# Performance work log

Hardware: AMD Instinct MI355X
Metric: run time of the kernel (lower is better)

Reference implementation:

```python
import math
import jax, jax.numpy as jnp
from jax import lax

D_MODEL = 1024
BATCH = 8
SEQ = 4096
DEPTH = 2

GRID_W = 64
CTX_LEN = 256

RET_HEADS = 4
RET_DK = 128
RET_DV = 256
RET_CHUNK = 128
RET_QK = RET_HEADS * RET_DK
RET_V = RET_HEADS * RET_DV

GLA_HEADS = 4
GLA_DK = 128
GLA_DV = 256
GLA_RANK = 16
GLA_CHUNK = 64
GLA_LOGIT_NORM = 16.0
GLA_QK = GLA_HEADS * GLA_DK
GLA_V = GLA_HEADS * GLA_DV

ROPE_BASE = 10000.0
EPS = 1e-6

IN_SPLITS = (RET_QK, RET_QK, RET_V, RET_V, GLA_QK, GLA_QK, GLA_V, GLA_V, GLA_RANK, D_MODEL, D_MODEL)
IN_WIDTH = 2 * RET_QK + 2 * RET_V + 2 * GLA_QK + 2 * GLA_V + GLA_RANK + 2 * D_MODEL


def rms_norm(x, gain):
    xf = x.astype(jnp.float32)
    y = xf * lax.rsqrt(jnp.mean(xf * xf, axis=-1, keepdims=True) + EPS)
    return (y * gain.astype(jnp.float32)).astype(x.dtype)


def modulation(cvec, w_ada, b_ada):
    m = jax.nn.silu(cvec) @ w_ada + b_ada
    return jnp.split(m, 3, axis=-1)


def split_columns(p):
    idx, acc = [], 0
    for w in IN_SPLITS[:-1]:
        acc += w
        idx.append(acc)
    return jnp.split(p, idx, axis=-1)


def to_heads(t, n_heads):
    b, l, w = t.shape
    return t.reshape(b, l, n_heads, w // n_heads).transpose(0, 2, 1, 3)


def from_heads(t):
    b, h, l, d = t.shape
    return t.transpose(0, 2, 1, 3).reshape(b, l, h * d)


def flip(t):
    return jnp.flip(t, axis=2)


def axial_rotary(rows):
    r_idx, c_idx = jnp.meshgrid(jnp.arange(rows), jnp.arange(GRID_W), indexing="ij")
    r_idx = r_idx.reshape(-1).astype(jnp.float32)
    c_idx = c_idx.reshape(-1).astype(jnp.float32)
    n_freq = RET_DK // 4
    inv_freq = ROPE_BASE ** (-jnp.arange(n_freq, dtype=jnp.float32) / n_freq)
    ang_r = r_idx[:, None] * inv_freq
    ang_c = c_idx[:, None] * inv_freq
    ang = jnp.stack([ang_r, ang_r, ang_c, ang_c], axis=1).reshape(-1, RET_DK)
    return jnp.cos(ang), jnp.sin(ang)


def apply_rotary(t, cos, sin):
    tr = t.reshape(*t.shape[:-1], 2, 2, RET_DK // 4)
    rot = jnp.concatenate([-tr[..., 1:, :], tr[..., :1, :]], axis=-2).reshape(t.shape)
    return t * cos + rot * sin


def retention_chunked(q, k, v, log_gamma, state0, strict):
    b, nh, seq, dk = q.shape
    dv = v.shape[-1]
    n = seq // RET_CHUNK
    qc = q.reshape(b, nh, n, RET_CHUNK, dk)
    kc = k.reshape(b, nh, n, RET_CHUNK, dk)
    vc = v.reshape(b, nh, n, RET_CHUNK, dv)
    pos = jnp.arange(RET_CHUNK, dtype=jnp.float32)
    diff = pos[:, None] - pos[None, :]
    keep = (diff > 0) if strict else (diff >= 0)
    decay = jnp.where(keep, jnp.exp(log_gamma[:, None, None] * jnp.where(keep, diff, 0.0)), 0.0)
    scores = jnp.einsum("bhnid,bhnjd->bhnij", qc, kc) * decay[None, :, None]
    intra = jnp.einsum("bhnij,bhnje->bhnie", scores, vc)
    lgv = log_gamma[None, :, None, None, None]
    k_dec = kc * jnp.exp(lgv * (RET_CHUNK - 1.0 - pos)[:, None])
    kv_chunk = jnp.einsum("bhncd,bhnce->bhnde", k_dec, vc)
    gamma_chunk = jnp.exp(log_gamma * RET_CHUNK)[None, :, None, None]

    def step(s, kv):
        return gamma_chunk * s + kv, s

    s_final, s_prev = lax.scan(step, state0, jnp.moveaxis(kv_chunk, 2, 0))
    s_prev = jnp.moveaxis(s_prev, 0, 2)
    q_dec = qc * jnp.exp(lgv * (pos + 1.0)[:, None])
    inter = jnp.einsum("bhncd,bhnde->bhnce", q_dec, s_prev)
    return (intra + inter).reshape(b, nh, seq, dv), s_final


def gla_chunked(q, k, v, log_a, state0, strict):
    b, nh, seq, dk = q.shape
    dv = v.shape[-1]
    n = seq // GLA_CHUNK
    qc = q.reshape(b, nh, n, GLA_CHUNK, dk)
    kc = k.reshape(b, nh, n, GLA_CHUNK, dk)
    vc = v.reshape(b, nh, n, GLA_CHUNK, dv)
    g = jnp.cumsum(log_a.reshape(b, nh, n, GLA_CHUNK, dk), axis=3)
    g_ref = g[:, :, :, GLA_CHUNK // 2 - 1:GLA_CHUNK // 2, :]
    g_last = g[:, :, :, -1:, :]
    q_rel = qc * jnp.exp(g - g_ref)
    k_rel = kc * jnp.exp(g_ref - g)
    pos = jnp.arange(GLA_CHUNK)
    keep = (pos[:, None] > pos[None, :]) if strict else (pos[:, None] >= pos[None, :])
    scores = jnp.where(keep, jnp.einsum("bhnid,bhnjd->bhnij", q_rel, k_rel), 0.0)
    intra = jnp.einsum("bhnij,bhnje->bhnie", scores, vc)
    kv_chunk = jnp.einsum("bhncd,bhnce->bhnde", kc * jnp.exp(g_last - g), vc)
    chunk_decay = jnp.exp(g_last[:, :, :, 0, :])

    def step(s, inp):
        a, kv = inp
        return a[..., None] * s + kv, s

    s_final, s_prev = lax.scan(step, state0, (jnp.moveaxis(chunk_decay, 2, 0), jnp.moveaxis(kv_chunk, 2, 0)))
    s_prev = jnp.moveaxis(s_prev, 0, 2)
    inter = jnp.einsum("bhncd,bhnde->bhnce", qc * jnp.exp(g), s_prev)
    return (intra + inter).reshape(b, nh, seq, dv), s_final


def gla_log_decay(z, w_up, b_up):
    logit = (z @ w_up + b_up).astype(jnp.float32)
    return to_heads(jax.nn.log_sigmoid(logit) / GLA_LOGIT_NORM, GLA_HEADS)


def token_mixers(u, w_in, ret_decay, gla_w_up, gla_b_up, rotary, init_states):
    p = u @ w_in
    rq, rk, rv, rg, gq, gk, gv, gg, glr, ma, mb = split_columns(p)
    s_rf0, s_rb0, s_gf0, s_gb0 = init_states
    rq = to_heads(rq, RET_HEADS) * RET_DK ** -0.5
    rk = to_heads(rk, RET_HEADS)
    if rotary is not None:
        cos, sin = rotary
        rq = apply_rotary(rq, cos, sin)
        rk = apply_rotary(rk, cos, sin)
    rv = to_heads(rv, RET_HEADS)
    log_gamma = jnp.log1p(-jnp.exp(ret_decay.astype(jnp.float32)))
    ret_f, s_rf = retention_chunked(rq, rk, rv, log_gamma[0], s_rf0, False)
    ret_b, s_rb = retention_chunked(flip(rq), flip(rk), flip(rv), log_gamma[1], s_rb0, True)
    ret = ret_f + flip(ret_b)
    gq = to_heads(gq, GLA_HEADS) * GLA_DK ** -0.5
    gk = to_heads(gk, GLA_HEADS)
    gv = to_heads(gv, GLA_HEADS)
    log_a_f = gla_log_decay(glr, gla_w_up[0], gla_b_up[0])
    log_a_b = gla_log_decay(glr, gla_w_up[1], gla_b_up[1])
    gla_f, s_gf = gla_chunked(gq, gk, gv, log_a_f, s_gf0, False)
    gla_b, s_gb = gla_chunked(flip(gq), flip(gk), flip(gv), flip(log_a_b), s_gb0, True)
    gla = gla_f + flip(gla_b)
    return (ret, gla, rg, gg, ma, mb), (s_rf, s_rb, s_gf, s_gb)


def head_group_norm(o, gain):
    of = o.astype(jnp.float32)
    mu = jnp.mean(of, axis=-1, keepdims=True)
    var = jnp.mean(jnp.square(of - mu), axis=-1, keepdims=True)
    return from_heads((of - mu) * lax.rsqrt(var + EPS)) * gain.astype(jnp.float32)


def head_rms_norm(o, gain):
    of = o.astype(jnp.float32)
    y = of * lax.rsqrt(jnp.mean(of * of, axis=-1, keepdims=True) + EPS)
    return from_heads(y) * gain.astype(jnp.float32)


def merge_branches(parts, ret_norm_gain, gla_norm_gain, w_branch_ret, w_branch_gla, w_out):
    ret, gla, rg, gg, ma, mb = parts
    dtype = rg.dtype
    y_ret = (head_group_norm(ret, ret_norm_gain).astype(dtype) * jax.nn.silu(rg)) @ w_branch_ret
    y_gla = (head_rms_norm(gla, gla_norm_gain).astype(dtype) * jax.nn.silu(gg)) @ w_branch_gla
    merged = jax.nn.sigmoid(ma) * y_ret + jax.nn.sigmoid(mb) * y_gla
    return merged @ w_out


def setup_inputs(seed: int = 0) -> dict:
    key = jax.random.key(seed)
    ks = jax.random.split(key, 18)

    def normal(k, shape, scale):
        return scale * jax.random.normal(k, shape, jnp.float32)

    ret_decay_base = -math.log(2.0) * (5.0 + jnp.arange(RET_HEADS, dtype=jnp.float32))
    return {
        "x": normal(ks[0], (BATCH, SEQ, D_MODEL), 1.0),
        "c": normal(ks[1], (BATCH, D_MODEL), 1.0),
        "ctx": normal(ks[2], (BATCH, CTX_LEN, D_MODEL), 1.0),
        "c_ctx": normal(ks[3], (D_MODEL,), 1.0),
        "norm_gain": 1.0 + normal(ks[4], (DEPTH, D_MODEL), 0.1),
        "w_ada": normal(ks[5], (DEPTH, D_MODEL, 3 * D_MODEL), 0.5 * D_MODEL ** -0.5),
        "b_ada": normal(ks[6], (DEPTH, 3 * D_MODEL), 0.02),
        "w_in": normal(ks[7], (DEPTH, D_MODEL, IN_WIDTH), D_MODEL ** -0.5),
        "ret_decay": ret_decay_base + normal(ks[8], (DEPTH, 2, RET_HEADS), 0.05),
        "gla_w_up": normal(ks[9], (DEPTH, 2, GLA_RANK, GLA_QK), GLA_RANK ** -0.5),
        "gla_b_up": normal(ks[10], (DEPTH, 2, GLA_QK), 0.1),
        "ret_norm_gain": 1.0 + normal(ks[11], (DEPTH, RET_V), 0.1),
        "gla_norm_gain": 1.0 + normal(ks[12], (DEPTH, GLA_V), 0.1),
        "w_branch_ret": normal(ks[13], (DEPTH, RET_V, D_MODEL), RET_V ** -0.5),
        "w_branch_gla": normal(ks[14], (DEPTH, GLA_V, D_MODEL), GLA_V ** -0.5),
        "w_out": normal(ks[15], (DEPTH, D_MODEL, D_MODEL), D_MODEL ** -0.5),
        "final_norm_gain": 1.0 + normal(ks[16], (D_MODEL,), 0.1),
    }


def reference(x, c, ctx, c_ctx, norm_gain, w_ada, b_ada, w_in, ret_decay, gla_w_up, gla_b_up,
              ret_norm_gain, gla_norm_gain, w_branch_ret, w_branch_gla, w_out, final_norm_gain):
    batch, n_latent = x.shape[0], x.shape[1]
    rows = n_latent // GRID_W
    rotary = axial_rotary(rows)
    zero_states = (
        jnp.zeros((batch, RET_HEADS, RET_DK, RET_DV), jnp.float32),
        jnp.zeros((batch, RET_HEADS, RET_DK, RET_DV), jnp.float32),
        jnp.zeros((batch, GLA_HEADS, GLA_DK, GLA_DV), jnp.float32),
        jnp.zeros((batch, GLA_HEADS, GLA_DK, GLA_DV), jnp.float32),
    )
    h_lat, h_ctx = x, ctx
    for l in range(DEPTH):
        shift_x, scale_x, gate_x = modulation(c, w_ada[l], b_ada[l])
        shift_c, scale_c, gate_c = modulation(c_ctx, w_ada[l], b_ada[l])
        u_ctx = rms_norm(h_ctx, norm_gain[l]) * (1.0 + scale_c) + shift_c
        ctx_parts, ctx_states = token_mixers(u_ctx, w_in[l], ret_decay[l], gla_w_up[l], gla_b_up[l],
                                             None, zero_states)
        u_lat = rms_norm(h_lat, norm_gain[l]) * (1.0 + scale_x[:, None, :]) + shift_x[:, None, :]
        lat_parts, _ = token_mixers(u_lat, w_in[l], ret_decay[l], gla_w_up[l], gla_b_up[l],
                                    rotary, ctx_states)
        h_lat = h_lat + gate_x[:, None, :] * merge_branches(
            lat_parts, ret_norm_gain[l], gla_norm_gain[l], w_branch_ret[l], w_branch_gla[l], w_out[l])
        if l < DEPTH - 1:
            h_ctx = h_ctx + gate_c * merge_branches(
                ctx_parts, ret_norm_gain[l], gla_norm_gain[l], w_branch_ret[l], w_branch_gla[l], w_out[l])
    return rms_norm(h_lat, final_norm_gain)
```

## Files before the change

kernel.hip:

```cpp
#include <hip/hip_runtime.h>
#include <hip/hip_cooperative_groups.h>
#include <cstdio>
namespace cg = cooperative_groups;

typedef unsigned short u16;
using bf16x8 = __attribute__((ext_vector_type(8))) short;
using bf16x4 = __attribute__((ext_vector_type(4))) short;
using f32x4  = __attribute__((ext_vector_type(4))) float;

#define NTHREADS 512
#define DM 1024
#define NB 8
#define SEQL 4096
#define CTXL 256
#define MLAT 32768
#define MCTX 2048
#define MTOT 34816
#define INW 8208

#define OFF_S    0ull
#define OFF_RG   (OFF_S   + (size_t)MTOT * 4096 * 2)
#define OFF_U    (OFF_RG  + (size_t)MTOT * 2048 * 2)
#define OFF_WT   (OFF_U   + (size_t)MTOT * 1024 * 2)
#define WT_ROWS  11392
#define OFF_GLR  (OFF_WT  + (size_t)WT_ROWS * 1024 * 2)
#define OFF_HCTX (OFF_GLR + (size_t)MTOT * 16 * 4)
#define OFF_MOD  (OFF_HCTX+ (size_t)MCTX * 1024 * 4)
#define OFF_ROT  (OFF_MOD + (size_t)2 * 9 * 3072 * 4)
#define OFF_BAR  (OFF_ROT + (size_t)64 * 32 * 2 * 4)
#define OFF_END  (OFF_BAR + 256)

#define WT_SCAN 0
#define WT_GATE 4224
#define WT_BRR  8320
#define WT_BRG  9344
#define WT_OUT  10368

#define LDS_BYTES 161792
#define SCAN_GB   80896

struct Params {
  const float* x; const float* c; const float* ctx; const float* c_ctx;
  const float* norm_gain; const float* w_ada; const float* b_ada; const float* w_in;
  const float* ret_decay; const float* gla_w_up; const float* gla_b_up;
  const float* ret_norm_gain; const float* gla_norm_gain;
  const float* w_br_ret; const float* w_br_gla; const float* w_out; const float* final_gain;
  float* out; char* ws;
};

__device__ __forceinline__ u16 f2bf(float f) {
  __bf16 h = (__bf16)f;
  return *(u16*)&h;
}
__device__ __forceinline__ float bf2f(u16 h) { return __uint_as_float(((unsigned)h) << 16); }
__device__ __forceinline__ float sigmoidf_(float x) { return __builtin_amdgcn_rcpf(1.f + __expf(-x)); }
__device__ __forceinline__ float siluf_(float x) { return x * __builtin_amdgcn_rcpf(1.f + __expf(-x)); }

__device__ __forceinline__ int opaque_tid() { int t = threadIdx.x; asm volatile("" : "+v"(t)); return t; }

__device__ __forceinline__ float wave_sum(float v) {
#pragma unroll
  for (int o = 32; o > 0; o >>= 1) v += __shfl_xor(v, o, 64);
  return v;
}

__device__ __forceinline__ const float* wt_src(const Params& p, int l, int n, int& ld) {
  if (n < WT_GATE) {
    int tile = n >> 7, cc = n & 127;
    int col;
    if (tile < 8) {
      int d = (cc & 64) | ((cc & 16) << 1) | ((cc & 32) >> 1) | (cc & 15);
      col = tile * 128 + d;
    } else if (tile < 16) col = 1024 + (tile - 8) * 128 + cc;
    else if (tile < 24) col = 3072 + (tile - 16) * 128 + cc;
    else if (tile < 32) col = 4096 + (tile - 24) * 128 + cc;
    else { if (cc >= 16) { ld = 0; return nullptr; } col = 6144 + cc; }
    ld = INW; return p.w_in + (size_t)l * DM * INW + col;
  } else if (n < WT_BRR) {
    int g = n - WT_GATE; int col;
    if (g < 1024) col = 2048 + g;
    else if (g < 2048) col = 5120 + (g - 1024);
    else if (g < 3072) col = 6160 + (g - 2048);
    else col = 7184 + (g - 3072);
    ld = INW; return p.w_in + (size_t)l * DM * INW + col;
  } else if (n < WT_BRG) { ld = DM; return p.w_br_ret + (size_t)l * DM * DM + (n - WT_BRR); }
  else if (n < WT_OUT)   { ld = DM; return p.w_br_gla + (size_t)l * DM * DM + (n - WT_BRG); }
  else                   { ld = DM; return p.w_out    + (size_t)l * DM * DM + (n - WT_OUT); }
}

#define WT_UNITS (178 * 4)
__device__ __forceinline__ void wt_unit(const Params& p, int l, int unit, char* smem) {
  float* tile = (float*)smem;
  int nb = unit >> 2, kg = unit & 3;
  int tid = opaque_tid();
  int n0 = nb * 64, kbase = kg * 256;
  float v[4][8];
  {
    int nl = tid & 63, kq = tid >> 6;
    int ld; const float* src = wt_src(p, l, n0 + nl, ld);
#pragma unroll
    for (int q = 0; q < 4; ++q)
#pragma unroll
      for (int i = 0; i < 8; ++i) v[q][i] = src ? src[(size_t)(kbase + q * 64 + kq + 8 * i) * ld] : 0.f;
  }
  u16* wt = (u16*)(p.ws + OFF_WT);
#pragma unroll
  for (int q = 0; q < 4; ++q) {
    __syncthreads();
    {
      int nl = tid & 63, kq = tid >> 6;
#pragma unroll
      for (int i = 0; i < 8; ++i) tile[(kq + 8 * i) * 65 + nl] = v[q][i];
    }
    __syncthreads();
    {
      int nl = tid >> 3, kq = tid & 7;
      bf16x8 o;
#pragma unroll
      for (int j = 0; j < 8; ++j) o[j] = (short)f2bf(tile[(kq * 8 + j) * 65 + nl]);
      *(bf16x8*)(wt + (size_t)(n0 + nl) * 1024 + kbase + q * 64 + kq * 8) = o;
    }
  }
  __syncthreads();
}

__device__ __forceinline__ void mod_unit(const Params& p, int unit, char* smem) {
  float* sc = (float*)smem;
  float* red = sc + 9 * 1024;
  int l = unit / 48, jb = unit % 48;
  int tid = opaque_tid();
  for (int i = tid; i < 9 * 1024; i += NTHREADS) {
    int r = i >> 10, k = i & 1023;
    float v = (r < 8) ? p.c[r * 1024 + k] : p.c_ctx[k];
    sc[i] = siluf_(v);
  }
  __syncthreads();
  int jl = tid & 63, kg = tid >> 6;
  int j = jb * 64 + jl;
  float acc[9];
#pragma unroll
  for (int r = 0; r < 9; ++r) acc[r] = 0.f;
  const float* w = p.w_ada + (size_t)l * DM * 3072 + j;
#pragma unroll 16
  for (int k = kg * 128; k < kg * 128 + 128; ++k) {
    float wv = w[(size_t)k * 3072];
#pragma unroll
    for (int r = 0; r < 9; ++r) acc[r] += sc[r * 1024 + k] * wv;
  }
#pragma unroll
  for (int r = 0; r < 9; ++r) red[(kg * 9 + r) * 64 + jl] = acc[r];
  __syncthreads();
  float* mod = (float*)(p.ws + OFF_MOD);
  for (int i = tid; i < 9 * 64; i += NTHREADS) {
    int r = i >> 6, jj = i & 63;
    float s = 0.f;
#pragma unroll
    for (int g = 0; g < 8; ++g) s += red[(g * 9 + r) * 64 + jj];
    mod[((size_t)l * 9 + r) * 3072 + jb * 64 + jj] = s + p.b_ada[l * 3072 + jb * 64 + jj];
  }
  __syncthreads();
}

__device__ __forceinline__ void rot_unit(const Params& p) {
  float* rot = (float*)(p.ws + OFF_ROT);
  for (int i = opaque_tid(); i < 64 * 32; i += NTHREADS) {
    int pos = i >> 5, f = i & 31;
    float inv = exp2f(-(float)f * (13.287712379549449f / 32.f));
    float ang = (float)pos * inv;
    rot[i * 2] = __cosf(ang);
    rot[i * 2 + 1] = __sinf(ang);
  }
}

__device__ __forceinline__ void phase_u(const Params& p, int l) {
  const int tid = opaque_tid(); int wave = tid >> 6, lane = tid & 63;
  const float* mod = (const float*)(p.ws + OFF_MOD) + (size_t)l * 9 * 3072;
  const float* gain = p.norm_gain + l * DM;
  u16* U = (u16*)(p.ws + OFF_U);
  for (int row = (blockIdx.x * 8 + wave) * 4; row < MTOT; row += gridDim.x * 32) {
    const float* h; int r;
    if (row < MLAT) { h = (l == 0 ? p.x : p.out) + (size_t)row * DM; r = row >> 12; }
    else { int cr = row - MLAT; h = (l == 0 ? p.ctx : (const float*)(p.ws + OFF_HCTX)) + (size_t)cr * DM; r = 8; }
    float4 v[4][4]; float ss[4];
#pragma unroll
    for (int q = 0; q < 4; ++q) {
      ss[q] = 0.f;
#pragma unroll
      for (int i = 0; i < 4; ++i) v[q][i] = *(const float4*)(h + q * DM + i * 256 + lane * 4);
    }
#pragma unroll
    for (int q = 0; q < 4; ++q) {
#pragma unroll
      for (int i = 0; i < 4; ++i) ss[q] += v[q][i].x * v[q][i].x + v[q][i].y * v[q][i].y + v[q][i].z * v[q][i].z + v[q][i].w * v[q][i].w;
      ss[q] = rsqrtf(wave_sum(ss[q]) * (1.f / 1024.f) + 1e-6f);
    }
    const float* sh = mod + r * 3072;
#pragma unroll
    for (int i = 0; i < 4; ++i) {
      int cidx = i * 256 + lane * 4;
      float4 g = *(const float4*)(gain + cidx);
      float4 s = *(const float4*)(sh + cidx);
      float4 sc = *(const float4*)(sh + 1024 + cidx);
      g.x *= (1.f + sc.x); g.y *= (1.f + sc.y); g.z *= (1.f + sc.z); g.w *= (1.f + sc.w);
#pragma unroll
      for (int q = 0; q < 4; ++q) {
        bf16x4 o;
        o[0] = (short)f2bf(v[q][i].x * ss[q] * g.x + s.x);
        o[1] = (short)f2bf(v[q][i].y * ss[q] * g.y + s.y);
        o[2] = (short)f2bf(v[q][i].z * ss[q] * g.z + s.z);
        o[3] = (short)f2bf(v[q][i].w * ss[q] * g.w + s.w);
        *(bf16x4*)(U + (size_t)(row + q) * DM + cidx) = o;
      }
    }
  }
}

__device__ __forceinline__ void phase_final(const Params& p) {
  const int tid = opaque_tid(); int wave = tid >> 6, lane = tid & 63;
  for (int row = (blockIdx.x * 8 + wave) * 4; row < MLAT; row += gridDim.x * 32) {
    float* h = p.out + (size_t)row * DM;
    float4 v[4][4]; float ss[4];
#pragma unroll
    for (int q = 0; q < 4; ++q) {
      ss[q] = 0.f;
#pragma unroll
      for (int i = 0; i < 4; ++i) v[q][i] = *(const float4*)(h + q * DM + i * 256 + lane * 4);
    }
#pragma unroll
    for (int q = 0; q < 4; ++q) {
#pragma unroll
      for (int i = 0; i < 4; ++i) ss[q] += v[q][i].x * v[q][i].x + v[q][i].y * v[q][i].y + v[q][i].z * v[q][i].z + v[q][i].w * v[q][i].w;
      ss[q] = rsqrtf(wave_sum(ss[q]) * (1.f / 1024.f) + 1e-6f);
    }
#pragma unroll
    for (int i = 0; i < 4; ++i) {
      int cidx = i * 256 + lane * 4;
      float4 g = *(const float4*)(p.final_gain + cidx);
#pragma unroll
      for (int q = 0; q < 4; ++q) {
        float4 o;
        o.x = v[q][i].x * ss[q] * g.x; o.y = v[q][i].y * ss[q] * g.y; o.z = v[q][i].z * ss[q] * g.z; o.w = v[q][i].w * ss[q] * g.w;
        *(float4*)(h + q * DM + cidx) = o;
      }
    }
  }
}

#define PG8_LAS __attribute__((address_space(3)))
typedef unsigned u32x4 __attribute__((ext_vector_type(4)));
namespace pg8 {
constexpr int BM = 256, BK = 64, HALF = 128, HTB = HALF * BK * 2, STAGE_BYTES = 8 * HTB, NXCD = 8, WGM = 8;
__device__ __forceinline__ int lds_byte(int r, int c) { const int st = (r >> 4) * 2 + (c >> 5), rr = r & 15, cc = c & 31, ob = rr * 64 + cc * 2; return st * 1024 + (ob ^ (((ob >> 9) & 1) << 5)); }
__device__ __forceinline__ void stage_rc(int b, int& R, int& C) { const int st = b / 1024, sb = b % 1024, swz = sb ^ (((sb >> 9) & 1) << 5); R = (st >> 1) * 16 + swz / 64; C = (st & 1) * 32 + (swz % 64) / 2; }
__device__ __forceinline__ int perm32(int rho) { const int n = rho >> 4, i = rho & 15; return 8 * (i >> 2) + 4 * n + (i & 3); }
struct Unit { int pm, pn; };
struct Gemm { const u16* A; const u16* Bt; int lda; int M, N, K; };
struct StaticOrder {
  int nM, nN, nwg, G, c;
  __device__ void init(int M, int N, int G_, int c_) { nM = M / BM; nN = N / BM; nwg = nM * nN; G = G_; c = c_; }
  __device__ bool next(int i, Unit& u) const {
    const long L = (long)i * G + c; if (L >= nwg) return false;
    int wgid = (int)L; { const int q = nwg / NXCD, r = nwg % NXCD, xcd = wgid % NXCD, off = wgid / NXCD; wgid = (xcd < r ? xcd * (q + 1) : r * (q + 1) + (xcd - r) * q) + off; }
    const int nig = WGM * nN, gid = wgid / nig, fm = gid * WGM, gsz = (nM - fm) < WGM ? (nM - fm) : WGM;
    u.pm = fm + ((wgid % nig) % gsz); u.pn = (wgid % nig) / gsz; return true;
  }
};
typedef __attribute__((ext_vector_type(2))) float cvt_f2_t;
typedef __attribute__((ext_vector_type(2))) __bf16 cvt_b2_t;
__device__ __forceinline__ unsigned cvt_pk_bf16(float lo, float hi) { cvt_f2_t f = {lo, hi}; cvt_b2_t r = __builtin_convertvector(f, cvt_b2_t); return __builtin_bit_cast(unsigned, r); }

template <class Epi>
__device__ __forceinline__ void gemm_phase(PG8_LAS unsigned char* lds, const Gemm g, const StaticOrder& S, const Epi& E, const int tid) {
  const int wid = __builtin_amdgcn_readfirstlane(tid >> 6), lane = tid & 63, wr = wid >> 2, wc = wid & 3, fr = lane & 15, fq = lane >> 4;
  const int K = g.K, nt = K / BK;
  unsigned voffA[2], voffB[2];
#pragma unroll
  for (int i = 0; i < 2; ++i) { int R, C; stage_rc(tid * 16 + i * 8192, R, C); const int Rb = Epi::PERM ? ((R & ~31) + perm32(R & 31)) : R;
    voffA[i] = (unsigned)(R * g.lda + C) * 2u; voffB[i] = (unsigned)(Rb * K + C) * 2u; }
  const size_t kstep = (size_t)(BK * 2);
  const size_t hstepA = (size_t)HALF * g.lda * 2, hstepB = (size_t)HALF * K * 2;
  const size_t tstepA = 2 * hstepA, tstepB = 2 * hstepB;
  const unsigned ldsw = (unsigned)wid * 1024u;
  const int aoff = lds_byte(wr * 64 + fr, fq * 8), boff = lds_byte(wc * 32 + fr, fq * 8);
#define PG8_SA(b, h) (((b) * 2 + (h)) * HTB)
#define PG8_SB(b, h) ((4 + (b) * 2 + (h)) * HTB)
#define PG8_STAGE(bufoff, gbase, voff) do { _Pragma("unroll") for (int _i = 0; _i < 2; ++_i) \
    __builtin_amdgcn_global_load_lds((const unsigned*)((const char*)(gbase) + (voff)[_i]), (PG8_LAS unsigned*)(lds + (bufoff) + ldsw + _i * 8192), 16, 0, 0); } while (0)
#define PG8_LDA(dst, b, h) do { _Pragma("unroll") for (int m = 0; m < 4; ++m) _Pragma("unroll") for (int k = 0; k < 2; ++k) dst[m][k] = *(const PG8_LAS bf16x8*)(lds + PG8_SA(b, h) + aoff + m * 2048 + k * 1024); } while (0)
#define PG8_LDB(dst, b, h) do { _Pragma("unroll") for (int n = 0; n < 2; ++n) _Pragma("unroll") for (int k = 0; k < 2; ++k) dst[n][k] = *(const PG8_LAS bf16x8*)(lds + PG8_SB(b, h) + boff + n * 2048 + k * 1024); } while (0)
#define PG8_MMA(ai, bj, At, Bt) do { __builtin_amdgcn_s_setprio(1); _Pragma("unroll") for (int m = 0; m < 4; ++m) _Pragma("unroll") for (int n = 0; n < 2; ++n) _Pragma("unroll") for (int k = 0; k < 2; ++k) \
    acc[ai][bj][m][n] = __builtin_amdgcn_mfma_f32_16x16x32_bf16(Bt[n][k], At[m][k], acc[ai][bj][m][n], 0, 0, 0); __builtin_amdgcn_s_setprio(0); } while (0)
#define PG8_WAIT_V(n) asm volatile("s_waitcnt vmcnt(" #n ")" ::: "memory")
#define PG8_WAIT_L(n) asm volatile("s_waitcnt lgkmcnt(" #n ")" ::: "memory")
#define PG8_BAR __builtin_amdgcn_s_barrier()
#define PG8_SCHED __builtin_amdgcn_sched_barrier(0)
  Unit cur, nxt; int ui = 0;
  if (!S.next(0, cur)) return;
  f32x4 acc[2][2][4][2];
#pragma unroll
  for (int a = 0; a < 2; ++a)
#pragma unroll
    for (int b = 0; b < 2; ++b)
#pragma unroll
      for (int m = 0; m < 4; ++m)
#pragma unroll
        for (int n = 0; n < 2; ++n) acc[a][b][m][n] = (f32x4){0.f, 0.f, 0.f, 0.f};
  bf16x8 At[4][2], B0[2][2], B1[2][2];
  const char* cA = (const char*)g.A + (size_t)cur.pm * tstepA; const char* cB = (const char*)g.Bt + (size_t)cur.pn * tstepB;
  PG8_STAGE(PG8_SB(0, 0), cB, voffB); PG8_STAGE(PG8_SA(0, 0), cA, voffA); PG8_STAGE(PG8_SB(0, 1), cB + hstepB, voffB); PG8_STAGE(PG8_SA(0, 1), cA + hstepA, voffA);
  if (wr == 1) PG8_BAR;
  PG8_WAIT_V(4); PG8_BAR;
  PG8_STAGE(PG8_SB(1, 0), cB + kstep, voffB); PG8_STAGE(PG8_SA(1, 0), cA + kstep, voffA); PG8_STAGE(PG8_SB(1, 1), cB + hstepB + kstep, voffB);
  PG8_WAIT_V(6); PG8_BAR;
  for (;;) {
    const bool has_next = S.next(ui + 1, nxt);
    const char* nA = has_next ? (const char*)g.A + (size_t)nxt.pm * tstepA : cA; const char* nB = has_next ? (const char*)g.Bt + (size_t)nxt.pn * tstepB : cB;
    for (int t = 0; t < nt; t += 2) {
      const bool last = (t == nt - 2);
      const char* a1 = cA + (size_t)(t + 1) * kstep;
      const char* a2 = last ? nA : cA + (size_t)(t + 2) * kstep; const char* b2 = last ? nB : cB + (size_t)(t + 2) * kstep;
      const char* a3 = a2 + kstep; const char* b3 = b2 + kstep;
      PG8_LDB(B0, 0, 0); PG8_SCHED; PG8_LDA(At, 0, 0); PG8_STAGE(PG8_SA(1, 1), a1 + hstepA, voffA);
      PG8_WAIT_L(8); PG8_BAR; PG8_WAIT_L(0); PG8_MMA(0, 0, At, B0); PG8_BAR; PG8_SCHED;
      PG8_LDB(B1, 0, 1); PG8_STAGE(PG8_SB(0, 0), b2, voffB);
      PG8_BAR; PG8_WAIT_L(0); PG8_MMA(0, 1, At, B1); PG8_BAR;
      PG8_LDA(At, 0, 1); PG8_STAGE(PG8_SA(0, 0), a2, voffA);
      PG8_BAR; PG8_WAIT_L(0); PG8_MMA(1, 0, At, B0); PG8_BAR; PG8_SCHED;
      PG8_STAGE(PG8_SB(0, 1), b2 + hstepB, voffB);
      PG8_WAIT_V(6); PG8_BAR; PG8_MMA(1, 1, At, B1); PG8_BAR;
      PG8_LDB(B0, 1, 0); PG8_SCHED; PG8_LDA(At, 1, 0); PG8_STAGE(PG8_SA(0, 1), a2 + hstepA, voffA);
      PG8_WAIT_L(8); PG8_BAR; PG8_WAIT_L(0); PG8_MMA(0, 0, At, B0); PG8_BAR; PG8_SCHED;
      PG8_LDB(B1, 1, 1); PG8_STAGE(PG8_SB(1, 0), b3, voffB);
      PG8_BAR; PG8_WAIT_L(0); PG8_MMA(0, 1, At, B1); PG8_BAR;
      PG8_LDA(At, 1, 1); PG8_STAGE(PG8_SA(1, 0), a3, voffA);
      PG8_BAR; PG8_WAIT_L(0); PG8_MMA(1, 0, At, B0); PG8_BAR; PG8_SCHED;
      PG8_STAGE(PG8_SB(1, 1), b3 + hstepB, voffB);
      PG8_WAIT_V(6); PG8_BAR; PG8_MMA(1, 1, At, B1); PG8_BAR;
    }
    E(acc, cur, wr, wc, fr, fq, lane);
    if (!has_next) break;
#pragma unroll
// ... 390 lines not shown
  } else {
    prepass_sweep<1>(GLRS, w2, b2, Sq, Ub, accF, accB);
    V0[512] = __expf(accF);
    V1[0] = __expf(accB);
  }
}

#define L_QR   0
#define L_KR   17408
#define L_V    34816
#define L_SGT  44032
#define L_P    61440
#undef  SCAN_GB
#define SCAN_GB 70656

__device__ __forceinline__ int off128(int row, int col) { return row * 272 + col * 2; }
__device__ __forceinline__ int off64(int row, int col) { return row * 144 + col * 2; }

template <int RS>
__device__ __forceinline__ bf16x8 tr_frag(unsigned img_addr, int r0, int c0, int lane) {
  const int g = lane >> 4, q = (lane & 15) >> 2, pp = lane & 3;
  unsigned a = img_addr + (unsigned)((r0 + 8 * g + q) * RS + (c0 + 4 * pp) * 2);
  bf16x4 lo, hi;
  asm volatile("ds_read_b64_tr_b16 %0, %2\n\tds_read_b64_tr_b16 %1, %2 offset:%3\n\ts_waitcnt lgkmcnt(0)"
               : "=&v"(lo), "=&v"(hi) : "v"(a), "n"(4 * RS) : "memory");
  bf16x8 r;
  r[0] = lo[0]; r[1] = lo[1]; r[2] = lo[2]; r[3] = lo[3]; r[4] = hi[0]; r[5] = hi[1]; r[6] = hi[2]; r[7] = hi[3];
  return r;
}

__device__ __forceinline__ bf16x8 scale8(bf16x8 v, float f) {
  bf16x8 o;
#pragma unroll
  for (int x = 0; x < 8; ++x) o[x] = (short)f2bf(bf2f((u16)v[x]) * f);
  return o;
}

__device__ __forceinline__ void lds_barrier() { asm volatile("s_waitcnt lgkmcnt(0)" ::: "memory"); __builtin_amdgcn_s_barrier(); asm volatile("" ::: "memory"); }

template <int branch>
__device__ __forceinline__ void scan_item(const Params& p, int l, int item, char* smem) {
  const int b = (item >> 4) & 7, h = (item >> 2) & 3, slice = item & 3;
  const int tid = opaque_tid(), wid = __builtin_amdgcn_readfirstlane(tid >> 6), lane = tid & 63;
  const int dir = wid >> 2, gw = wid & 3, gt = tid & 255;
  const int fr = lane & 15, fq = lane >> 4;
  char* G = smem + dir * SCAN_GB;
  const unsigned Ga = (unsigned)(size_t)G;
  const u16* S = (const u16*)(p.ws + OFF_S);
  u16* RG = (u16*)(p.ws + OFF_RG);
  const u16* qsrc; unsigned qstride;
  if (branch == 0) { qsrc = S + h * 128; qstride = 4096; }
  else if (dir == 0) { qsrc = S + 2048 + h * 128; qstride = 4096; }
  else { qsrc = (l == 0 ? (const u16*)p.out : (const u16*)(p.ws + OFF_U)) + h * 128; qstride = 1024; }
  const int voff = branch * 2048 + 1024 + h * 256 + slice * 64;
  const int ooff = branch * 1024 + h * 256 + slice * 64;
  float lg = 0.f, egc = 1.f;
  if (branch == 0) { lg = __logf(1.f - __expf(p.ret_decay[(l * 2 + dir) * 4 + h])); egc = __expf(32.f * lg); }
  const float* VECS = (const float*)(p.ws + OFF_VECS) + ((size_t)(dir * 544 + b * 68) * 2) * 512 + h * 128;
  f32x4 st[2][4];
#pragma unroll
  for (int m = 0; m < 2; ++m)
#pragma unroll
    for (int n = 0; n < 4; ++n) st[m][n] = (f32x4){0.f, 0.f, 0.f, 0.f};

  const int qj = gt >> 4, qc = gt & 15;
  const int vj = gt >> 3, vc = gt & 7;
  bf16x8 pq[4], pk[4], pv[2];
  float4 peg[2], pel[2];
  auto prefetch = [&](int s) {
    int base, cid;
    if (s < 4) { int cc = dir ? 3 - s : s; base = MLAT + b * 256 + cc * 64; cid = cc; }
    else { int c = s - 4; int cc = dir ? 63 - c : c; base = b * 4096 + cc * 64; cid = 4 + cc; }
#pragma unroll
    for (int i = 0; i < 4; ++i) {
      int jp = qj + 16 * i;
      unsigned ro = (unsigned)(base + (dir ? 63 - jp : jp)) * qstride + qc * 8;
      pq[i] = *(const bf16x8*)(qsrc + ro);
      pk[i] = *(const bf16x8*)(qsrc + ro + 512);
    }
#pragma unroll
    for (int i = 0; i < 2; ++i) {
      int jp = vj + 32 * i;
      pv[i] = *(const bf16x8*)(S + (size_t)(base + (dir ? 63 - jp : jp)) * 4096 + voff + vc * 8);
    }
    if (branch == 1) {
#pragma unroll
      for (int m = 0; m < 2; ++m) {
        int d0 = gw * 32 + m * 16 + fq * 4;
        peg[m] = *(const float4*)(VECS + (size_t)cid * 1024 + d0);
        pel[m] = *(const float4*)(VECS + (size_t)cid * 1024 + 512 + d0);
      }
    }
  };
  prefetch(0);
  __syncthreads();

  for (int s = 0; s < 68; ++s) {
    int base; bool first; bool wout;
    if (s < 4) { int cc = dir ? 3 - s : s; base = MLAT + b * 256 + cc * 64; first = s < 2; wout = (l == 0); }
    else { int c = s - 4; int cc = dir ? 63 - c : c; base = b * 4096 + cc * 64; first = c < 32; wout = true; }
    float4 eg[2], el[2];
#pragma unroll
    for (int m = 0; m < 2; ++m) {
      if (branch == 1) { eg[m] = peg[m]; el[m] = pel[m]; }
      else { eg[m] = make_float4(egc, egc, egc, egc); el[m] = eg[m]; }
    }
#pragma unroll
    for (int i = 0; i < 4; ++i) {
      int jp = qj + 16 * i;
      bf16x8 qv = pq[i], kv_ = pk[i];
      if (branch == 0) {
        float fqs = __expf((float)(jp - 31) * lg), fks = __expf((float)(31 - jp) * lg);
        qv = scale8(qv, fqs); kv_ = scale8(kv_, fks);
      }
      *(bf16x8*)(G + L_QR + off128(jp, qc * 8)) = qv;
      *(bf16x8*)(G + L_KR + off128(jp, qc * 8)) = kv_;
    }
#pragma unroll
    for (int i = 0; i < 2; ++i) *(bf16x8*)(G + L_V + off64(vj + 32 * i, vc * 8)) = pv[i];
#pragma unroll
    for (int m = 0; m < 2; ++m) {
      int d0 = gw * 32 + m * 16 + fq * 4;
#pragma unroll
      for (int n = 0; n < 4; ++n) {
        int e = n * 16 + fr;
        bf16x4 o4;
        o4[0] = (short)f2bf(st[m][n][0] * eg[m].x); o4[1] = (short)f2bf(st[m][n][1] * eg[m].y);
        o4[2] = (short)f2bf(st[m][n][2] * eg[m].z); o4[3] = (short)f2bf(st[m][n][3] * eg[m].w);
        *(bf16x4*)(G + L_SGT + off128(e, d0)) = o4;
      }
    }
    u16 oldv[4][4];
    u16* dstb = RG + (size_t)base * 2048 + ooff + fr;
    if (wout && !first) {
#pragma unroll
      for (int r = 0; r < 4; ++r) {
        int ip = gw * 16 + fq * 4 + r;
        unsigned ro = (unsigned)(dir ? 63 - ip : ip) * 2048u;
#pragma unroll
        for (int n = 0; n < 4; ++n) oldv[r][n] = dstb[ro + n * 16];
      }
    }
    if (s + 1 < 68) prefetch(s + 1);
    lds_barrier();
    f32x4 pt[4], o[4];
#pragma unroll
    for (int n = 0; n < 4; ++n) { pt[n] = (f32x4){0.f, 0.f, 0.f, 0.f}; o[n] = (f32x4){0.f, 0.f, 0.f, 0.f}; }
#pragma unroll
    for (int ks = 0; ks < 4; ++ks) {
      int kc = ks * 32 + fq * 8;
      bf16x8 qa = *(const bf16x8*)(G + L_QR + off128(gw * 16 + fr, kc));
#pragma unroll
      for (int n = 0; n < 4; ++n) {
        bf16x8 ka = *(const bf16x8*)(G + L_KR + off128(n * 16 + fr, kc));
        bf16x8 sb = *(const bf16x8*)(G + L_SGT + off128(n * 16 + fr, kc));
        pt[n] = __builtin_amdgcn_mfma_f32_16x16x32_bf16(ka, qa, pt[n], 0, 0, 0);
        o[n] = __builtin_amdgcn_mfma_f32_16x16x32_bf16(qa, sb, o[n], 0, 0, 0);
      }
    }
    {
      const int ip = gw * 16 + fr;
#pragma unroll
      for (int n = 0; n < 4; ++n) {
        const int j0 = n * 16 + fq * 4;
        bf16x4 w;
#pragma unroll
        for (int r = 0; r < 4; ++r) {
          int jp = j0 + r;
          bool keep = dir ? (ip > jp) : (ip >= jp);
          w[r] = (short)f2bf(keep ? pt[n][r] : 0.f);
        }
        *(bf16x4*)(G + L_P + off64(ip, j0)) = w;
      }
    }
    asm volatile("s_waitcnt lgkmcnt(0)" ::: "memory");
    {
      const int tg = lane >> 4, tq = (lane & 15) >> 2, tp = lane & 3;
      const unsigned ka0 = Ga + L_KR + (unsigned)((8 * tg + tq) * 272 + (gw * 32 + 4 * tp) * 2);
      const unsigned va0 = Ga + L_V + (unsigned)((8 * tg + tq) * 144 + (4 * tp) * 2);
#pragma unroll
      for (int m = 0; m < 2; ++m) {
        f32x4 kv[4];
#pragma unroll
        for (int n = 0; n < 4; ++n) kv[n] = (f32x4){0.f, 0.f, 0.f, 0.f};
#pragma unroll
        for (int ks = 0; ks < 2; ++ks) {
          int kc = ks * 32 + fq * 8;
          bf16x4 r0, r1, r2, r3, r4, r5, r6, r7, r8, r9;
          asm volatile(
              "ds_read_b64_tr_b16 %0, %10\n\tds_read_b64_tr_b16 %1, %10 offset:1088\n\t"
              "ds_read_b64_tr_b16 %2, %11\n\tds_read_b64_tr_b16 %3, %11 offset:576\n\t"
              "ds_read_b64_tr_b16 %4, %11 offset:32\n\tds_read_b64_tr_b16 %5, %11 offset:608\n\t"
              "ds_read_b64_tr_b16 %6, %11 offset:64\n\tds_read_b64_tr_b16 %7, %11 offset:640\n\t"
              "ds_read_b64_tr_b16 %8, %11 offset:96\n\tds_read_b64_tr_b16 %9, %11 offset:672\n\t"
              "s_waitcnt lgkmcnt(0)"
              : "=&v"(r0), "=&v"(r1), "=&v"(r2), "=&v"(r3), "=&v"(r4), "=&v"(r5), "=&v"(r6), "=&v"(r7), "=&v"(r8), "=&v"(r9)
              : "v"(ka0 + (unsigned)(ks * 32 * 272 + m * 32)), "v"(va0 + (unsigned)(ks * 32 * 144))
              : "memory");
          bf16x8 km = __builtin_shufflevector(r0, r1, 0, 1, 2, 3, 4, 5, 6, 7);
          bf16x8 vb[4];
          vb[0] = __builtin_shufflevector(r2, r3, 0, 1, 2, 3, 4, 5, 6, 7);
          vb[1] = __builtin_shufflevector(r4, r5, 0, 1, 2, 3, 4, 5, 6, 7);
          vb[2] = __builtin_shufflevector(r6, r7, 0, 1, 2, 3, 4, 5, 6, 7);
          vb[3] = __builtin_shufflevector(r8, r9, 0, 1, 2, 3, 4, 5, 6, 7);
          bf16x8 pa;
          if (m == 0) pa = *(const bf16x8*)(G + L_P + off64(gw * 16 + fr, kc));
#pragma unroll
          for (int n = 0; n < 4; ++n) {
            if (m == 0) o[n] = __builtin_amdgcn_mfma_f32_16x16x32_bf16(pa, vb[n], o[n], 0, 0, 0);
            kv[n] = __builtin_amdgcn_mfma_f32_16x16x32_bf16(km, vb[n], kv[n], 0, 0, 0);
          }
        }
#pragma unroll
        for (int n = 0; n < 4; ++n) {
          st[m][n][0] = eg[m].x * el[m].x * st[m][n][0] + el[m].x * kv[n][0];
          st[m][n][1] = eg[m].y * el[m].y * st[m][n][1] + el[m].y * kv[n][1];
          st[m][n][2] = eg[m].z * el[m].z * st[m][n][2] + el[m].z * kv[n][2];
          st[m][n][3] = eg[m].w * el[m].w * st[m][n][3] + el[m].w * kv[n][3];
        }
      }
    }
    if (wout) {
#pragma unroll
      for (int r = 0; r < 4; ++r) {
        int ip = gw * 16 + fq * 4 + r;
        unsigned ro = (unsigned)(dir ? 63 - ip : ip) * 2048u;
#pragma unroll
        for (int n = 0; n < 4; ++n) {
          float v = o[n][r];
          if (!first) v += bf2f(oldv[r][n]);
          dstb[ro + n * 16] = f2bf(v);
        }
      }
    }
    __syncthreads();
  }
}

#define NPHASE 18
__device__ __forceinline__ void run_phase(const Params& p, int ph, char* smem) {
  const int nblk = gridDim.x, bid = blockIdx.x;
  if (ph == 0) {
#ifdef REP_P0
    for (int rep = 0; rep < REP_P0; ++rep)
#endif
    for (int u = bid; u < WT_UNITS + 96 + 1; u += nblk) {
      if (u < 96) mod_unit(p, u, smem);
      else if (u == 96) rot_unit(p);
      else wt_unit(p, 0, u - 97, smem);
    }
    return;
  }
  if (ph == NPHASE - 1) { phase_final(p); return; }
  const int l = (ph - 1) / 8, sp = (ph - 1) % 8;
  PG8_LAS unsigned char* lds = (PG8_LAS unsigned char*)smem;
  switch (sp) {
    case 0:
      phase_u(p, l);
      if (l == 1) for (int u = bid; u < WT_UNITS; u += nblk) wt_unit(p, 1, u, smem);
      break;
    case 1: {
      pg8::Gemm g{(const u16*)(p.ws + OFF_U), (const u16*)(p.ws + OFF_WT) + (size_t)WT_SCAN * 1024, 1024, MTOT, 4096, 1024};
      pg8::StaticOrder S; S.init(g.M, g.N, nblk, bid);
      EpiScanIn E{(u16*)(p.ws + OFF_S), (const float*)(p.ws + OFF_ROT)};
      pg8::gemm_phase(lds, g, S, E, opaque_tid());
    } break;
    case 2:
      for (int t = bid; t < 256; t += nblk) gla_prepass_unit(p, l, t, smem);
      for (int t = 1024 + (bid + 96) % nblk; t < 1088; t += nblk) gla_prepass_unit1(p, l, t, smem);
      break;
    case 3:
#ifdef REP_SCAN
      for (int rep = 0; rep < REP_SCAN; ++rep)
#endif
      for (int t = bid; t < 256; t += nblk) { if (t < 128) scan_item<0>(p, l, t, smem); else scan_item<1>(p, l, t, smem); } break;
    case 4:
      if (l != 0) phase_u(p, l);
      phase_stats(p, l);
      break;
    case 5: {
      pg8::Gemm g{(const u16*)(p.ws + OFF_U), (const u16*)(p.ws + OFF_WT) + (size_t)WT_GATE * 1024, 1024, l == 0 ? MTOT : MLAT, 4096, 1024};
      pg8::StaticOrder S; S.init(g.M, g.N, nblk, bid);
      EpiGate E{(const u16*)(p.ws + OFF_RG), (const float*)(p.ws + OFF_STATS), (u16*)(p.ws + OFF_S), p.ret_norm_gain + l * 1024, p.gla_norm_gain + l * 1024};
      pg8::gemm_phase(lds, g, S, E, opaque_tid());
    } break;
    case 6: {
#pragma unroll 1
      for (int pass = 0; pass < 2; ++pass) {
        pg8::Gemm g{(const u16*)(p.ws + OFF_S) + 2048 + pass * 1024, (const u16*)(p.ws + OFF_WT) + (size_t)(WT_BRR + pass * 1024) * 1024, 4096, l == 0 ? MTOT : MLAT, 1024, 1024};
        pg8::StaticOrder S; S.init(g.M, g.N, nblk, bid);
        EpiMerge E{(const u16*)(p.ws + OFF_S), (u16*)(p.ws + OFF_U), pass};
        pg8::gemm_phase(lds, g, S, E, opaque_tid());
      }
    } break;
    case 7: {
      pg8::Gemm g{(const u16*)(p.ws + OFF_U), (const u16*)(p.ws + OFF_WT) + (size_t)WT_OUT * 1024, 1024, l == 0 ? MTOT : MLAT, 1024, 1024};
      pg8::StaticOrder S; S.init(g.M, g.N, nblk, bid);
      EpiOut E{l == 0 ? p.x : p.out, p.ctx, p.out, (float*)(p.ws + OFF_HCTX), (const float*)(p.ws + OFF_MOD) + (size_t)l * 9 * 3072};
      pg8::gemm_phase(lds, g, S, E, opaque_tid());
    } break;
  }
}

__device__ __forceinline__ void grid_barrier(unsigned* cnt, unsigned target) {
  asm volatile("s_waitcnt vmcnt(0)" ::: "memory");
  __syncthreads();
  if (threadIdx.x == 0) {
    __builtin_amdgcn_fence(__ATOMIC_RELEASE, "agent");
    asm volatile("s_waitcnt vmcnt(0)" ::: "memory");
    __hip_atomic_fetch_add(cnt, 1u, __ATOMIC_RELAXED, __HIP_MEMORY_SCOPE_AGENT);
    while (__hip_atomic_load(cnt, __ATOMIC_RELAXED, __HIP_MEMORY_SCOPE_AGENT) < target) __builtin_amdgcn_s_sleep(1);
    __builtin_amdgcn_fence(__ATOMIC_ACQUIRE, "agent");
    asm volatile("s_waitcnt vmcnt(0)" ::: "memory");
  }
  __syncthreads();
}

__global__ void __launch_bounds__(NTHREADS) mega(Params p, int ph_lo, int ph_hi, int coop) {
  extern __shared__ __attribute__((aligned(16))) char smem[];
  for (int ph = ph_lo; ph < ph_hi; ++ph) {
    run_phase(p, ph, smem);
    if (coop && ph + 1 < ph_hi) {
      if (ph == ph_lo) cg::this_grid().sync();
      else grid_barrier((unsigned*)(p.ws + OFF_BAR), (unsigned)(ph - ph_lo) * gridDim.x);
    }
  }
}

extern "C" void kernel_launch(void* const* d_in, const int* in_sizes, int n_in,
                              void* d_out, int out_size, void* d_ws, size_t ws_size,
                              hipStream_t stream) {
  Params p{};
  p.x = (const float*)d_in[0]; p.c = (const float*)d_in[1]; p.ctx = (const float*)d_in[2]; p.c_ctx = (const float*)d_in[3];
  p.norm_gain = (const float*)d_in[4]; p.w_ada = (const float*)d_in[5]; p.b_ada = (const float*)d_in[6]; p.w_in = (const float*)d_in[7];
  p.ret_decay = (const float*)d_in[8]; p.gla_w_up = (const float*)d_in[9]; p.gla_b_up = (const float*)d_in[10];
  p.ret_norm_gain = (const float*)d_in[11]; p.gla_norm_gain = (const float*)d_in[12];
  p.w_br_ret = (const float*)d_in[13]; p.w_br_gla = (const float*)d_in[14]; p.w_out = (const float*)d_in[15]; p.final_gain = (const float*)d_in[16];
  p.out = (float*)d_out; p.ws = (char*)d_ws;
  static int grid_blocks = 0;
  if (!grid_blocks) {
    hipFuncSetAttribute((const void*)mega, hipFuncAttributeMaxDynamicSharedMemorySize, LDS_BYTES);
    int dev = 0, cus = 0, per_cu = 0;
    hipGetDevice(&dev);
    hipDeviceGetAttribute(&cus, hipDeviceAttributeMultiprocessorCount, dev);
    hipOccupancyMaxActiveBlocksPerMultiprocessor(&per_cu, mega, NTHREADS, LDS_BYTES);
    if (per_cu < 1) per_cu = 1;
    grid_blocks = cus * 1;
  }
#ifdef MULTI_LAUNCH
  for (int ph = 0; ph < NPHASE; ++ph) {
    mega<<<dim3(grid_blocks), dim3(NTHREADS), LDS_BYTES, stream>>>(p, ph, ph + 1, 0);
  }
#else
  hipMemsetAsync((char*)d_ws + OFF_BAR, 0, 256, stream);
  int lo = 0, hi = NPHASE, coop = 1;
  void* args[] = {&p, &lo, &hi, &coop};
  hipError_t e = hipLaunchCooperativeKernel((void*)mega, dim3(grid_blocks), dim3(NTHREADS), args, LDS_BYTES, stream);
  if (e != hipSuccess) fprintf(stderr, "cooperative launch failed: %s (grid %d)\n", hipGetErrorString(e), grid_blocks);
#endif
}
```

Before: 3.633 ms.

## Replace flat grid barrier with hierarchical per-XCD barrier

```diff
diff --git a/kernel.hip b/kernel.hip
--- a/kernel.hip
+++ b/kernel.hip
@@ -28,7 +28,7 @@
 #define OFF_MOD  (OFF_HCTX+ (size_t)MCTX * 1024 * 4)
 #define OFF_ROT  (OFF_MOD + (size_t)2 * 9 * 3072 * 4)
 #define OFF_BAR  (OFF_ROT + (size_t)64 * 32 * 2 * 4)
-#define OFF_END  (OFF_BAR + 256)
+#define OFF_END  (OFF_BAR + 16384)
 
 #define WT_SCAN 0
 #define WT_GATE 4224
@@ -36,7 +36,8 @@
 #define WT_BRG  9344
 #define WT_OUT  10368
 
-#define LDS_BYTES 161792
+#define XB_LDS_OFF 161792
+#define LDS_BYTES 161808
 #define SCAN_GB   80896
 
 struct Params {
@@ -1033,27 +1034,76 @@
   }
 }
 
-__device__ __forceinline__ void grid_barrier(unsigned* cnt, unsigned target) {
+#define XB_TMO      128
+#define XB_XCNT(j)  (256  + 64 * (j))
+#define XB_XSUB(j)  (1280 + 64 * (j))
+#define XB_XGEN(j)  (2304 + 64 * (j))
+#define XB_TOP      3328
+#define XB_TOPGEN   3392
+#define XCD_BAR_WORDS 3456
+#define XB_SPIN_CAP (1u << 18)
+__device__ __forceinline__ unsigned xb_ld(unsigned* p)              { return __hip_atomic_load(p, __ATOMIC_RELAXED, __HIP_MEMORY_SCOPE_AGENT); }
+__device__ __forceinline__ unsigned xb_add(unsigned* p, unsigned v) { return __hip_atomic_fetch_add(p, v, __ATOMIC_RELAXED, __HIP_MEMORY_SCOPE_AGENT); }
+__device__ __forceinline__ unsigned xb_xcc_id() { return (unsigned)__builtin_amdgcn_s_getreg((3 << 11) | 20) & 0xFu; }
+#define XB_SPIN(cond, bar) do { unsigned _sp = 0; while (cond) { __builtin_amdgcn_s_sleep(1); \
+    if ((++_sp & 255u) == 0u) { if (xb_ld(&(bar)[XB_TMO])) break; if (_sp > XB_SPIN_CAP) { atomicAdd(&(bar)[XB_TMO], 1u); break; } } } } while (0)
+
+__device__ __forceinline__ void xcd_barrier_complete(unsigned* bar, unsigned x, unsigned& nloc, unsigned& nx) {
+  const unsigned G = gridDim.x * gridDim.y * gridDim.z;
+  unsigned sum, cnt, mine, sp = 0u;
+  for (;;) {
+    sum = 0u; cnt = 0u; mine = 0u;
+#pragma unroll
+    for (unsigned j = 0; j < 16; ++j) { const unsigned c = xb_ld(&bar[XB_XCNT(j)]); sum += c; cnt += (c > 0u) ? 1u : 0u; mine = (j == x) ? c : mine; }
+    if (sum == G) break;
+    __builtin_amdgcn_s_sleep(1);
+    if ((++sp & 255u) == 0u) { if (xb_ld(&bar[XB_TMO])) break; if (sp > XB_SPIN_CAP) { atomicAdd(&bar[XB_TMO], 1u); break; } }
+  }
+  nloc = mine > 0u ? mine : 1u; nx = cnt > 0u ? cnt : 1u;
+}
+
+__device__ __forceinline__ void xcd_barrier(unsigned* bar, volatile unsigned* st) {
   asm volatile("s_waitcnt vmcnt(0)" ::: "memory");
   __syncthreads();
   if (threadIdx.x == 0) {
-    __builtin_amdgcn_fence(__ATOMIC_RELEASE, "agent");
-    asm volatile("s_waitcnt vmcnt(0)" ::: "memory");
-    __hip_atomic_fetch_add(cnt, 1u, __ATOMIC_RELAXED, __HIP_MEMORY_SCOPE_AGENT);
-    while (__hip_atomic_load(cnt, __ATOMIC_RELAXED, __HIP_MEMORY_SCOPE_AGENT) < target) __builtin_amdgcn_s_sleep(1);
-    __builtin_amdgcn_fence(__ATOMIC_ACQUIRE, "agent");
-    asm volatile("s_waitcnt vmcnt(0)" ::: "memory");
+    const unsigned x = xb_xcc_id();
+    __builtin_amdgcn_s_waitcnt(0);
+    unsigned nloc = st[0], nx = st[1];
+    if (nloc == 0u) { xcd_barrier_complete(bar, x, nloc, nx); st[0] = nloc; st[1] = nx; }
+    const unsigned old = xb_add(&bar[XB_XSUB(x)], 1u);
+    const unsigned gen = old / nloc;
+    if (old + 1u == (gen + 1u) * nloc) {
+      __builtin_amdgcn_fence(__ATOMIC_RELEASE, "agent");
+      asm volatile("s_waitcnt vmcnt(0)" ::: "memory");
+      const unsigned og = xb_add(&bar[XB_TOP], 1u);
+      const unsigned tg = og / nx;
+      if (og + 1u == (tg + 1u) * nx) xb_add(&bar[XB_TOPGEN], 1u);
+      else XB_SPIN(xb_ld(&bar[XB_TOPGEN]) == tg, bar);
+      __builtin_amdgcn_fence(__ATOMIC_ACQUIRE, "agent");
+      xb_add(&bar[XB_XGEN(x)], 1u);
+      asm volatile("s_waitcnt vmcnt(0)" ::: "memory");
+    } else {
+      XB_SPIN(xb_ld(&bar[XB_XGEN(x)]) == gen, bar);
+      __builtin_amdgcn_fence(__ATOMIC_ACQUIRE, "agent");
+      asm volatile("s_waitcnt vmcnt(0)" ::: "memory");
+    }
   }
   __syncthreads();
 }
 
 __global__ void __launch_bounds__(NTHREADS) mega(Params p, int ph_lo, int ph_hi, int coop) {
   extern __shared__ __attribute__((aligned(16))) char smem[];
+  volatile unsigned* xst = (volatile unsigned*)(smem + XB_LDS_OFF);
+  unsigned* xbar = (unsigned*)(p.ws + OFF_BAR);
+  if (coop) {
+    if (threadIdx.x == 0) { xst[0] = 0u; xst[1] = 0u; (void)xb_add(&xbar[XB_XCNT(xb_xcc_id())], 1u); }
+    __syncthreads();
+  }
   for (int ph = ph_lo; ph < ph_hi; ++ph) {
     run_phase(p, ph, smem);
     if (coop && ph + 1 < ph_hi) {
       if (ph == ph_lo) cg::this_grid().sync();
-      else grid_barrier((unsigned*)(p.ws + OFF_BAR), (unsigned)(ph - ph_lo) * gridDim.x);
+      else xcd_barrier(xbar, xst);
     }
   }
 }
@@ -1083,7 +1133,7 @@
     mega<<<dim3(grid_blocks), dim3(NTHREADS), LDS_BYTES, stream>>>(p, ph, ph + 1, 0);
   }
 #else
-  hipMemsetAsync((char*)d_ws + OFF_BAR, 0, 256, stream);
+  hipMemsetAsync((char*)d_ws + OFF_BAR, 0, 16384, stream);
   int lo = 0, hi = NPHASE, coop = 1;
   void* args[] = {&p, &lo, &hi, &coop};
   hipError_t e = hipLaunchCooperativeKernel((void*)mega, dim3(grid_blocks), dim3(NTHREADS), args, LDS_BYTES, stream);
```

Result: faster. 3.439 ms (-5.3%).
